# Performance work log

Measured on AMD Instinct MI355X. Metric: run time of the kernel, lower is better.

## Reference

```python
"""Hybrid autoregressive decoder trunk, DEPTH layers with parallel head groups (Hymba-style).

Each layer: RMSNorm -> one combined input projection whose columns are partitioned among
  (A) differential attention (4 heads, ALiBi, causal, swept in 128-query blocks),
  (B) sliding-window GQA (window 128) with learned per-head sinks and ALiBi, banded blocks,
  (C) RWKV-7 time mixing (token shift, data-dependent decay, generalized delta-rule state),
-> per-group outputs concatenated (512 + 512 + 1024 = D_MODEL) -> one output projection -> residual add;
then RMSNorm -> SwiGLU FFN -> residual add. One final RMSNorm.
Input x: (BATCH, SEQ, D_MODEL) float32. Output: (BATCH, SEQ, D_MODEL).
"""
import math
import jax, jax.numpy as jnp
from jax import lax
import numpy as np

D_MODEL = 2048
BATCH = 1
SEQ = 8192
DEPTH = 4

DIFF_HEADS = 4
DIFF_QK_DIM = 64
DIFF_V_DIM = 2 * DIFF_QK_DIM
DIFF_WIDTH = DIFF_HEADS * DIFF_V_DIM
DIFF_QK_COLS = DIFF_HEADS * 2 * DIFF_QK_DIM
SWA_Q_HEADS = 8
SWA_KV_HEADS = 2
SWA_GROUP = SWA_Q_HEADS // SWA_KV_HEADS
SWA_HEAD_DIM = 64
SWA_WINDOW = 128
SWA_WIDTH = SWA_Q_HEADS * SWA_HEAD_DIM
SWA_KV_COLS = SWA_KV_HEADS * SWA_HEAD_DIM
RWKV_HEADS = 16
RWKV_HEAD_DIM = 64
RWKV_WIDTH = RWKV_HEADS * RWKV_HEAD_DIM
DECAY_LORA = 96
ICLR_LORA = 96
GATE_LORA = 256
RWKV_COLS = 3 * RWKV_WIDTH + DECAY_LORA + ICLR_LORA + GATE_LORA

MIX_WIDTH = DIFF_WIDTH + SWA_WIDTH + RWKV_WIDTH
IN_COLS = 2 * DIFF_QK_COLS + DIFF_WIDTH + SWA_WIDTH + 2 * SWA_KV_COLS + RWKV_COLS
FFN_HIDDEN = (8 * D_MODEL + 3 * 256 - 1) // (3 * 256) * 256

ALIBI_HEADS = DIFF_HEADS + SWA_Q_HEADS
Q_BLOCK = 128
NORM_EPS = 1e-5
RWKV_GN_EPS = 64e-5
NEG_INF = -1e30


def _split(z, sizes):
    out, start = [], 0
    for s in sizes:
        out.append(z[..., start:start + s])
        start += s
    return out


def rms_norm(x, g):
    xf = x.astype(jnp.float32)
    y = xf * lax.rsqrt(jnp.mean(xf * xf, axis=-1, keepdims=True) + NORM_EPS)
    return (y * g.astype(jnp.float32)).astype(x.dtype)


def alibi_slopes():
    idx = jnp.arange(1, ALIBI_HEADS + 1, dtype=jnp.float32)
    m = jnp.exp2(-8.0 * idx / ALIBI_HEADS)
    diff_idx = np.arange(2, ALIBI_HEADS, 3)
    swa_idx = np.setdiff1d(np.arange(ALIBI_HEADS), diff_idx)
    return m[diff_idx], m[swa_idx]


def token_shift(h, mu):
    prev = jnp.pad(h, ((0, 0), (1, 0), (0, 0)))[:, :-1]
    return h + (prev - h) * mu


def diff_attention(q, k, v, lam, lambda_init, subln_g, slopes):
    b, t = q.shape[:2]
    nblk = t // Q_BLOCK
    qf = q.astype(jnp.float32) * (DIFF_QK_DIM ** -0.5)
    kf = k.astype(jnp.float32)
    vf = v.astype(jnp.float32)
    q_blocks = jnp.moveaxis(qf.reshape(b, nblk, Q_BLOCK, DIFF_HEADS, 2, DIFF_QK_DIM), 1, 0)
    kpos = jnp.arange(t)

    def one_block(args):
        q_blk, blk = args
        s = jnp.einsum('bqhcd,bkhcd->bhcqk', q_blk, kf)
        qpos = blk * Q_BLOCK + jnp.arange(Q_BLOCK)
        dist = qpos[:, None] - kpos[None, :]
        s = s - slopes[None, :, None, None, None] * dist.astype(jnp.float32)
        s = jnp.where(dist >= 0, s, NEG_INF)
        p = jax.nn.softmax(s, axis=-1)
        w = p[:, :, 0] - lam * p[:, :, 1]
        return jnp.einsum('bhqk,bkhe->bqhe', w, vf)

    o = lax.map(one_block, (q_blocks, jnp.arange(nblk)))
    o = jnp.moveaxis(o, 0, 1).reshape(b, t, DIFF_HEADS, DIFF_V_DIM)
    o = o * lax.rsqrt(jnp.mean(o * o, axis=-1, keepdims=True) + NORM_EPS)
    o = o * subln_g.astype(jnp.float32) * (1.0 - lambda_init)
    return o.reshape(b, t, DIFF_WIDTH)


def sliding_window_attention(q, k, v, sinks, slopes):
    b, t = q.shape[:2]
    W = SWA_WINDOW
    nb = t // W
    qb = (q.astype(jnp.float32) * (SWA_HEAD_DIM ** -0.5)).reshape(
        b, nb, W, SWA_KV_HEADS, SWA_GROUP, SWA_HEAD_DIM)

    def band(z):
        zb = z.astype(jnp.float32).reshape(b, nb, W, SWA_KV_HEADS, SWA_HEAD_DIM)
        prev = jnp.pad(zb, ((0, 0), (1, 0), (0, 0), (0, 0), (0, 0)))[:, :-1]
        return jnp.concatenate([prev, zb], axis=2)

    kw, vw = band(k), band(v)
    s = jnp.einsum('bnqhgd,bnkhd->bnhgqk', qb, kw)
    i = jnp.arange(W)
    j = jnp.arange(2 * W)
    dist = i[:, None] + W - j[None, :]
    key_abs = jnp.arange(nb)[:, None, None] * W - W + j[None, None, :]
    valid = (dist >= 0) & (dist < W) & (key_abs >= 0)
    bias = -slopes.reshape(SWA_KV_HEADS, SWA_GROUP)[:, :, None, None] * dist.astype(jnp.float32)
    s = jnp.where(valid[None, :, None, None], s + bias, NEG_INF)
    sink = jnp.broadcast_to(
        sinks.astype(jnp.float32).reshape(SWA_KV_HEADS, SWA_GROUP)[None, None, :, :, None, None],
        s.shape[:-1] + (1,))
    p = jax.nn.softmax(jnp.concatenate([s, sink], axis=-1), axis=-1)[..., :-1]
    o = jnp.einsum('bnhgqk,bnkhd->bnqhgd', p, vw)
    return o.reshape(b, t, SWA_WIDTH)


def wkv7_scan(r, w, k, v, a, bvec):
    b, t, H, N = r.shape

    def step(S, inp):
        r_t, w_t, k_t, v_t, a_t, b_t = inp
        sa = jnp.einsum('bhvk,bhk->bhv', S, a_t)
        S = S * w_t[:, :, None, :] + sa[..., None] * b_t[:, :, None, :] + v_t[..., None] * k_t[:, :, None, :]
        return S, jnp.einsum('bhvk,bhk->bhv', S, r_t)

    xs = tuple(jnp.moveaxis(z, 1, 0) for z in (r, w, k, v, a, bvec))
    S0 = jnp.zeros((b, H, N, N), jnp.float32)
    _, y = lax.scan(step, S0, xs)
    return jnp.moveaxis(y, 0, 1)


def rwkv7_time_mix(feats, w0, w2, a0, a2, g2, k_k, k_a, r_k, ln_w, ln_b):
    b, t = feats.shape[:2]
    H, N = RWKV_HEADS, RWKV_HEAD_DIM
    f32 = jnp.float32
    r, k, v, wl, al, gl = _split(feats.astype(f32),
                                 [RWKV_WIDTH] * 3 + [DECAY_LORA, ICLR_LORA, GATE_LORA])
    logw = -jax.nn.softplus(-(w0.astype(f32) + jnp.tanh(wl) @ w2.astype(f32))) - 0.5
    decay = jnp.exp(-jnp.exp(logw))
    a = jax.nn.sigmoid(a0.astype(f32) + al @ a2.astype(f32))
    g = jax.nn.sigmoid(gl) @ g2.astype(f32)

    def hs(z):
        return z.reshape(b, t, H, N)

    kk = hs(k * k_k.astype(f32))
    kk = kk / jnp.maximum(jnp.sqrt(jnp.sum(kk * kk, axis=-1, keepdims=True)), 1e-12)
    k = k * (1.0 + (a - 1.0) * k_a.astype(f32))
    r4, k4, v4, a4 = hs(r), hs(k), hs(v), hs(a)
    y = wkv7_scan(r4, hs(decay), k4, v4, -kk, kk * a4)
    mu = jnp.mean(y, axis=-1, keepdims=True)
    var = jnp.mean(jnp.square(y - mu), axis=-1, keepdims=True)
    y = ((y - mu) * lax.rsqrt(var + RWKV_GN_EPS)).reshape(b, t, RWKV_WIDTH)
    y = y * ln_w.astype(f32) + ln_b.astype(f32)
    bonus = jnp.sum(r4 * k4 * r_k.astype(f32), axis=-1, keepdims=True) * v4
    y = y + bonus.reshape(b, t, RWKV_WIDTH)
    return y * g


def setup_inputs(seed: int = 0) -> dict:
    key = jax.random.key(seed)
    ks = jax.random.split(key, 22)
    f32 = jnp.float32
    L = DEPTH

    def nrm(k, shape, scale):
        return jax.random.normal(k, shape, f32) * scale

    return {
        'x': nrm(ks[0], (BATCH, SEQ, D_MODEL), 1.0),
        'attn_norm_g': 1.0 + nrm(ks[1], (L, D_MODEL), 0.02),
        'w_in': nrm(ks[2], (L, D_MODEL, IN_COLS), D_MODEL ** -0.5),
        'diff_lambda': nrm(ks[3], (L, 4, DIFF_QK_DIM), 0.1),
        'diff_subln_g': 1.0 + nrm(ks[4], (L, DIFF_V_DIM), 0.02),
        'swa_sinks': nrm(ks[5], (L, SWA_Q_HEADS), 0.5),
        'rwkv_mu': jax.random.uniform(ks[6], (L, RWKV_COLS), f32),
        'rwkv_w0': jax.random.uniform(ks[7], (L, RWKV_WIDTH), f32, minval=-5.0, maxval=0.0),
        'rwkv_w2': nrm(ks[8], (L, DECAY_LORA, RWKV_WIDTH), 0.3 * DECAY_LORA ** -0.5),
        'rwkv_a0': nrm(ks[9], (L, RWKV_WIDTH), 0.2),
        'rwkv_a2': nrm(ks[10], (L, ICLR_LORA, RWKV_WIDTH), 0.3 * ICLR_LORA ** -0.5),
        'rwkv_g2': nrm(ks[11], (L, GATE_LORA, RWKV_WIDTH), GATE_LORA ** -0.5),
        'rwkv_k_k': 0.85 + nrm(ks[12], (L, RWKV_WIDTH), 0.02),
        'rwkv_k_a': 1.0 + nrm(ks[13], (L, RWKV_WIDTH), 0.02),
        'rwkv_r_k': nrm(ks[14], (L, RWKV_HEADS, RWKV_HEAD_DIM), 0.1),
        'rwkv_ln_w': 1.0 + nrm(ks[15], (L, RWKV_WIDTH), 0.02),
        'rwkv_ln_b': nrm(ks[16], (L, RWKV_WIDTH), 0.02),
        'w_out': nrm(ks[17], (L, MIX_WIDTH, D_MODEL), MIX_WIDTH ** -0.5),
        'ffn_norm_g': 1.0 + nrm(ks[18], (L, D_MODEL), 0.02),
        'w_gate_up': nrm(ks[19], (L, D_MODEL, 2 * FFN_HIDDEN), D_MODEL ** -0.5),
        'w_down': nrm(ks[20], (L, FFN_HIDDEN, D_MODEL), FFN_HIDDEN ** -0.5),
        'final_norm_g': 1.0 + nrm(ks[21], (D_MODEL,), 0.02),
    }


def reference(x, attn_norm_g, w_in, diff_lambda, diff_subln_g, swa_sinks, rwkv_mu,
              rwkv_w0, rwkv_w2, rwkv_a0, rwkv_a2, rwkv_g2, rwkv_k_k, rwkv_k_a, rwkv_r_k,
              rwkv_ln_w, rwkv_ln_b, w_out, ffn_norm_g, w_gate_up, w_down, final_norm_g):
    b, t, _ = x.shape
    diff_slopes, swa_slopes = alibi_slopes()
    for l in range(DEPTH):
        h = rms_norm(x, attn_norm_g[l])
        proj = h @ w_in[l]
        qa, ka, va, qb, kb, vb, rw = _split(
            proj, [DIFF_QK_COLS, DIFF_QK_COLS, DIFF_WIDTH, SWA_WIDTH, SWA_KV_COLS, SWA_KV_COLS, RWKV_COLS])

        lambda_init = 0.8 - 0.6 * math.exp(-0.3 * l)
        lamv = diff_lambda[l].astype(jnp.float32)
        lam = jnp.exp(jnp.sum(lamv[0] * lamv[1])) - jnp.exp(jnp.sum(lamv[2] * lamv[3])) + lambda_init
        ya = diff_attention(qa.reshape(b, t, DIFF_HEADS, 2, DIFF_QK_DIM),
                            ka.reshape(b, t, DIFF_HEADS, 2, DIFF_QK_DIM),
                            va.reshape(b, t, DIFF_HEADS, DIFF_V_DIM),
                            lam, lambda_init, diff_subln_g[l], diff_slopes)

        yb = sliding_window_attention(qb.reshape(b, t, SWA_Q_HEADS, SWA_HEAD_DIM),
                                      kb.reshape(b, t, SWA_KV_HEADS, SWA_HEAD_DIM),
                                      vb.reshape(b, t, SWA_KV_HEADS, SWA_HEAD_DIM),
                                      swa_sinks[l], swa_slopes)

        feats = token_shift(rw, rwkv_mu[l])
        yc = rwkv7_time_mix(feats, rwkv_w0[l], rwkv_w2[l], rwkv_a0[l], rwkv_a2[l], rwkv_g2[l],
                            rwkv_k_k[l], rwkv_k_a[l], rwkv_r_k[l], rwkv_ln_w[l], rwkv_ln_b[l])

        mix = jnp.concatenate([ya.astype(x.dtype), yb.astype(x.dtype), yc.astype(x.dtype)], axis=-1)
        x = x + mix @ w_out[l]

        h = rms_norm(x, ffn_norm_g[l])
        gate, up = _split(h @ w_gate_up[l], [FFN_HIDDEN, FFN_HIDDEN])
        x = x + (jax.nn.silu(gate) * up) @ w_down[l]
    return rms_norm(x, final_norm_g)
```

## Files before the change

### kernel.hip

```cpp
#include <hip/hip_runtime.h>
#include <hip/hip_cooperative_groups.h>
#include <cstdio>
#include <cstdint>
namespace cg = cooperative_groups;

#define LAS __attribute__((address_space(3)))
typedef unsigned short bf16_t;
typedef short bf16x8 __attribute__((ext_vector_type(8)));
typedef float f32x4 __attribute__((ext_vector_type(4)));
typedef float f32x2 __attribute__((ext_vector_type(2)));
typedef float f32x16 __attribute__((ext_vector_type(16)));
typedef unsigned u32x4 __attribute__((ext_vector_type(4)));
typedef unsigned u32x2 __attribute__((ext_vector_type(2)));
typedef __bf16 bf16x2_t __attribute__((ext_vector_type(2)));

constexpr int M = 8192, DM = 2048, INC = 5824, INCP = 5888, FF = 5632, GU = 11264, RW0 = 2304, RWC = 3520;
constexpr int NL = 4, NCH = 64, CL = 128;
constexpr float EPS = 1e-5f, LOG2E = 1.4426950408889634f;
constexpr float QSC = 0.125f * LOG2E;

constexpr size_t MiB = 1u << 20;
constexpr size_t SZ_WIN = (size_t)INCP * DM * 2, SZ_WOUT = (size_t)DM * DM * 2, SZ_WGU = (size_t)GU * DM * 2, SZ_WDN = (size_t)DM * FF * 2;
constexpr size_t SZ_W2T = 1024 * 128 * 2, SZ_G2T = 1024 * 256 * 2;
constexpr size_t LW_WIN = 0, LW_WOUT = LW_WIN + SZ_WIN, LW_WGU = LW_WOUT + SZ_WOUT, LW_WDN = LW_WGU + SZ_WGU, LW_W2T = LW_WDN + SZ_WDN,
// ... 308 lines not shown
        ss = wave_sum(ss); if (lane < 32) ssqA[(size_t)m * 32 + lane] = lane == 0 ? ss : 0.f; }
}

__device__ __forceinline__ void phase_prep1(KP p, int l, LAS unsigned char* lds, int gw, int NGW, int wave, int lane) {
    const bf16_t* PROJ = (const bf16_t*)(p->ws + WS_PROJ);
    LAS unsigned short* tile = (LAS unsigned short*)(lds + wave * 8448);
    bf16_t* VAT = (bf16_t*)(p->ws + WS_VAT); bf16_t* VBT = (bf16_t*)(p->ws + WS_VBT);
    for (int it = gw; it < 128 * 10; it += NGW) {
        const int tb = it / 10, g = it % 10, t0 = tb * 64; const int cbase = g < 8 ? 1024 + 64 * g : 2176 + 64 * (g - 8);
        bf16_t* dst = g < 8 ? VAT + (size_t)(64 * g) * M : VBT + (size_t)(64 * (g - 8)) * M;
#pragma unroll
        for (int i = 0; i < 8; ++i) { const int row = i * 8 + (lane >> 3), ch = lane & 7; const u32x4 v = *(const u32x4*)(PROJ + (size_t)(t0 + row) * INCP + cbase + 8 * ch);
            LAS unsigned* d = (LAS unsigned*)(tile + row * 66 + 8 * ch); d[0] = v.x; d[1] = v.y; d[2] = v.z; d[3] = v.w; }
        asm volatile("s_waitcnt lgkmcnt(0)" ::: "memory");
#pragma unroll
        for (int i = 0; i < 8; ++i) { const int c = i * 8 + (lane >> 3), tch = lane & 7, j = tch >> 1, hi = tch & 1; unsigned short v[8];
#pragma unroll
            for (int s = 0; s < 8; ++s) v[s] = tile[(16 * j + (s & 3) + 8 * (s >> 2) + 4 * hi) * 66 + c];
            u32x4 o; o.x = v[0] | ((unsigned)v[1] << 16); o.y = v[2] | ((unsigned)v[3] << 16); o.z = v[4] | ((unsigned)v[5] << 16); o.w = v[6] | ((unsigned)v[7] << 16);
            *(u32x4*)(dst + (size_t)c * M + t0 + 16 * j + 8 * hi) = o; }
        asm volatile("s_waitcnt lgkmcnt(0)" ::: "memory");
    }
    const float* mu = p->in[6] + (size_t)l * RWC;
    float* R = (float*)(p->ws + WS_R); float* KR = (float*)(p->ws + WS_KR); float* V = (float*)(p->ws + WS_V);
    bf16_t* AW = (bf16_t*)(p->ws + WS_AW); bf16_t* AA = (bf16_t*)(p->ws + WS_AA); bf16_t* AG = (bf16_t*)(p->ws + WS_AG);
    float knmax = 0.f;
    for (int t = gw; t < M; t += NGW) {
        const bf16_t* cur = PROJ + (size_t)t * INCP + RW0;
        {   const u32x4 kv = *(const u32x4*)(PROJ + (size_t)t * INCP + 512 + 8 * lane);
            float a0 = bflo(kv.x), a1 = bfhi(kv.x), a2 = bflo(kv.y), a3 = bfhi(kv.y), a4 = bflo(kv.z), a5 = bfhi(kv.z), a6 = bflo(kv.w), a7 = bfhi(kv.w);
            float ss = (a0 * a0 + a1 * a1) + (a2 * a2 + a3 * a3) + (a4 * a4 + a5 * a5) + (a6 * a6 + a7 * a7);
            ss += dppm<0xB1>(ss); ss += dppm<0x4E>(ss); ss += dppm<0x141>(ss); knmax = fmaxf(knmax, ss); }
        for (int it = 0; it < 7; ++it) { const int ch = it * 64 + lane; if (ch >= 440) break; const int j0 = ch * 8;
            const u32x4 c4 = *(const u32x4*)(cur + j0); u32x4 p4 = (u32x4){0u, 0u, 0u, 0u}; if (t > 0) p4 = *(const u32x4*)(cur - INCP + j0);
            const f32x4 m0 = *(const f32x4*)(mu + j0), m1 = *(const f32x4*)(mu + j0 + 4);
            float f[8]; const unsigned cw[4] = {c4.x, c4.y, c4.z, c4.w}, pw[4] = {p4.x, p4.y, p4.z, p4.w};
#pragma unroll
            for (int q = 0; q < 4; ++q) { const float c0 = bflo(cw[q]), c1 = bfhi(cw[q]), p0 = bflo(pw[q]), p1 = bfhi(pw[q]);
                const float mu0 = q < 2 ? m0[2 * q] : m1[2 * q - 4], mu1 = q < 2 ? m0[2 * q + 1] : m1[2 * q - 3];
                f[2 * q] = c0 + (p0 - c0) * mu0; f[2 * q + 1] = c1 + (p1 - c1) * mu1; }
            if (j0 < 3072) { float* dstp = (j0 < 1024 ? R + j0 : j0 < 2048 ? KR + (j0 - 1024) : V + (j0 - 2048)) + (size_t)t * 1024;
                *(f32x4*)dstp = (f32x4){f[0], f[1], f[2], f[3]}; *(f32x4*)(dstp + 4) = (f32x4){f[4], f[5], f[6], f[7]}; }
            else { bf16_t* dstp;
                if (j0 < 3168) { dstp = AW + (size_t)t * 128 + (j0 - 3072);
#pragma unroll
                    for (int q = 0; q < 8; ++q) f[q] = tanhf(f[q]); }
                else if (j0 < 3264) { dstp = AA + (size_t)t * 128 + (j0 - 3168); }
                else { dstp = AG + (size_t)t * 256 + (j0 - 3264);
#pragma unroll
                    for (int q = 0; q < 8; ++q) f[q] = sigmoidf_(f[q]); }
                u32x4 o; o.x = cvtpk(f[0], f[1]); o.y = cvtpk(f[2], f[3]); o.z = cvtpk(f[4], f[5]); o.w = cvtpk(f[6], f[7]); *(u32x4*)dstp = o; }
        }
        if (lane < 4) *(u32x4*)(AW + (size_t)t * 128 + 96 + 8 * lane) = (u32x4){0u, 0u, 0u, 0u};
        else if (lane < 8) *(u32x4*)(AA + (size_t)t * 128 + 96 + 8 * (lane - 4)) = (u32x4){0u, 0u, 0u, 0u};
    }
    {   LAS float* kr = (LAS float*)(lds + 8 * 8448);
        if ((lane & 7) == 0) kr[wave * 8 + (lane >> 3)] = knmax;
        __syncthreads();
        if (wave == 0 && lane < 8) { float m = kr[lane];
#pragma unroll
            for (int w2 = 1; w2 < 8; ++w2) m = fmaxf(m, kr[w2 * 8 + lane]);
            ((float*)(p->ws + WS_KNP))[(size_t)(gw >> 3) * 8 + lane] = m; }
        __syncthreads(); }
}

__device__ __forceinline__ void phase_prep2(KP p, int l, int gw, int NGW, int lane) {
    const float* KR = (const float*)(p->ws + WS_KR); const float* A = (const float*)(p->ws + WS_A);
    float* KF = (float*)(p->ws + WS_KF); float* AN = (float*)(p->ws + WS_AN); float* BB = (float*)(p->ws + WS_BB);
    const float* k_k = p->in[12] + l * 1024; const float* k_a = p->in[13] + l * 1024;
    const int c0 = 16 * lane;
    for (int t = gw; t < M; t += NGW) { const size_t o = (size_t)t * 1024 + c0; float n2 = 0.f; f32x4 kkv[4], kr[4], av[4];
#pragma unroll
        for (int q = 0; q < 4; ++q) { kr[q] = *(const f32x4*)(KR + o + 4 * q); av[q] = *(const f32x4*)(A + o + 4 * q); kkv[q] = kr[q] * *(const f32x4*)(k_k + c0 + 4 * q);
            n2 += (kkv[q][0] * kkv[q][0] + kkv[q][1] * kkv[q][1]) + (kkv[q][2] * kkv[q][2] + kkv[q][3] * kkv[q][3]); }
        n2 = quad_sum(n2); const float inv = 1.0f / fmaxf(sqrtf(n2), 1e-12f);
#pragma unroll
        for (int q = 0; q < 4; ++q) { const f32x4 kk = kkv[q] * inv; const f32x4 ka = *(const f32x4*)(k_a + c0 + 4 * q);
            *(f32x4*)(KF + o + 4 * q) = kr[q] * (1.0f + (av[q] - 1.0f) * ka); *(f32x4*)(AN + o + 4 * q) = -kk; *(f32x4*)(BB + o + 4 * q) = kk * av[q]; }
    }
}

template <int MODE>
__device__ __forceinline__ void scan_task(KP p, int l, LAS unsigned char* wl, int c, int h, int lane) {
    constexpr int NR = MODE == 0 ? 3 : (MODE == 1 ? 4 : 5);
    constexpr int SB = 4;
    LAS float* vec = (LAS float*)wl;
    LAS float* ybuf = (LAS float*)(wl + 6 * SB * 256);
    const float* src[5] = {(const float*)(p->ws + WS_DEC), (const float*)(p->ws + WS_KR), (const float*)(p->ws + WS_A), (const float*)(p->ws + WS_V), (const float*)(p->ws + WS_R)};
    const int rb = lane >> 2, cb = lane & 3, t0 = c * CL;
    f32x2 s[4][8];
    if (MODE == 0) {
#pragma unroll
        for (int r = 0; r < 4; ++r)
#pragma unroll
            for (int q = 0; q < 8; ++q) { s[r][q].x = (4 * rb + r == 16 * cb + 2 * q) ? 1.f : 0.f; s[r][q].y = (4 * rb + r == 16 * cb + 2 * q + 1) ? 1.f : 0.f; }
    } else if (MODE == 1) {
#pragma unroll
        for (int r = 0; r < 4; ++r)
#pragma unroll
            for (int q = 0; q < 8; ++q) s[r][q] = (f32x2){0.f, 0.f};
    } else {
        const float* SI = (const float*)(p->ws + WS_SI) + ((size_t)(h * NCH + c)) * 4096;
#pragma unroll
        for (int x = 0; x < 16; ++x) { const f32x4 v = *(const f32x4*)(SI + (16 * cb + x) * 64 + 4 * rb);
#pragma unroll
            for (int r = 0; r < 4; ++r) { if (x & 1) s[r][x >> 1].y = v[r]; else s[r][x >> 1].x = v[r]; } }
    }
    float lnw = 0.f, lnb = 0.f, rk = 0.f;
    if (MODE == 2) { lnw = p->in[15][l * 1024 + 64 * h + lane]; lnb = p->in[16][l * 1024 + 64 * h + lane]; rk = p->in[14][l * 1024 + 64 * h + lane]; }
    const int lst = lane >> 4, lq = lane & 15;
    const f32x4 kk4 = *(const f32x4*)(p->in[12] + l * 1024 + 64 * h + 4 * lq), ka4 = *(const f32x4*)(p->in[13] + l * 1024 + 64 * h + 4 * lq);
    const size_t goff = (size_t)(t0 + lst) * 1024 + 64 * h + 4 * lq;
    f32x4 pre[NR];
#pragma unroll
    for (int v = 0; v < NR; ++v) pre[v] = *(const f32x4*)(src[v] + goff);
    for (int sb = 0; sb < CL / SB; ++sb) {
        {
            const f32x4 kr = pre[1], av = pre[2]; const f32x4 kkv = kr * kk4;
            float n2 = (kkv[0] * kkv[0] + kkv[1] * kkv[1]) + (kkv[2] * kkv[2] + kkv[3] * kkv[3]); n2 = row16_sum(n2);
            const float inv = 1.0f / fmaxf(sqrtf(n2), 1e-12f); const f32x4 kkn = kkv * inv;
            LAS float* vw = vec + lst * 64 + 4 * lq;
            *(LAS f32x4*)(vw + 0 * SB * 64) = pre[0]; *(LAS f32x4*)(vw + 1 * SB * 64) = -kkn; *(LAS f32x4*)(vw + 2 * SB * 64) = kkn * av;
            if (MODE != 0) { *(LAS f32x4*)(vw + 3 * SB * 64) = kr * (1.0f + (av - 1.0f) * ka4); *(LAS f32x4*)(vw + 4 * SB * 64) = pre[3]; }
            if (MODE == 2) *(LAS f32x4*)(vw + 5 * SB * 64) = pre[NR - 1]; }
        if (sb + 1 < CL / SB) {
#pragma unroll
            for (int v = 0; v < NR; ++v) pre[v] = *(const f32x4*)(src[v] + goff + (size_t)(SB * (sb + 1)) * 1024);
        }
#pragma unroll 1
        for (int st = 0; st < SB; ++st) {
            const LAS float* vb = vec + st * 64 + 16 * cb;
            float sa[4];
            {   f32x2 a2[8];
#pragma unroll
                for (int q = 0; q < 4; ++q) { const f32x4 y = *(const LAS f32x4*)(vb + 1 * SB * 64 + 4 * q); a2[2 * q] = (f32x2){y[0], y[1]}; a2[2 * q + 1] = (f32x2){y[2], y[3]}; }
#pragma unroll
                for (int r = 0; r < 4; ++r) { f32x2 a = s[r][0] * a2[0];
#pragma unroll
                    for (int q = 1; q < 8; ++q) a = s[r][q] * a2[q] + a;
                    sa[r] = quad_sum(a.x + a.y); } }
            f32x4 vv = (f32x4){0.f, 0.f, 0.f, 0.f};
            if (MODE != 0) vv = *(const LAS f32x4*)(vec + (4 * SB + st) * 64 + 4 * rb);
#pragma unroll
            for (int q = 0; q < 4; ++q) { const f32x4 w4 = *(const LAS f32x4*)(vb + 0 * SB * 64 + 4 * q), b4 = *(const LAS f32x4*)(vb + 2 * SB * 64 + 4 * q);
                const f32x2 w0 = (f32x2){w4[0], w4[1]}, w1 = (f32x2){w4[2], w4[3]}, b0 = (f32x2){b4[0], b4[1]}, b1 = (f32x2){b4[2], b4[3]};
                if (MODE == 0) {
#pragma unroll
                    for (int r = 0; r < 4; ++r) { s[r][2 * q] = s[r][2 * q] * w0 + b0 * sa[r]; s[r][2 * q + 1] = s[r][2 * q + 1] * w1 + b1 * sa[r]; }
                } else { const f32x4 k4 = *(const LAS f32x4*)(vb + 3 * SB * 64 + 4 * q); const f32x2 k0 = (f32x2){k4[0], k4[1]}, k1 = (f32x2){k4[2], k4[3]};
#pragma unroll
                    for (int r = 0; r < 4; ++r) { s[r][2 * q] = s[r][2 * q] * w0 + (b0 * sa[r] + k0 * vv[r]); s[r][2 * q + 1] = s[r][2 * q + 1] * w1 + (b1 * sa[r] + k1 * vv[r]); }
                } }
            if (MODE == 2) {
                f32x2 r2[8];
#pragma unroll
                for (int q = 0; q < 4; ++q) { const f32x4 x = *(const LAS f32x4*)(vb + 5 * SB * 64 + 4 * q); r2[2 * q] = (f32x2){x[0], x[1]}; r2[2 * q + 1] = (f32x2){x[2], x[3]}; }
                f32x4 yv;
#pragma unroll
                for (int r = 0; r < 4; ++r) { f32x2 a = s[r][0] * r2[0];
#pragma unroll
                    for (int q = 1; q < 8; ++q) a = s[r][q] * r2[q] + a;
                    yv[r] = quad_sum(a.x + a.y); }
                if (cb == 0) *(LAS f32x4*)(ybuf + st * 64 + 4 * rb) = yv;
            }
        }
        if (MODE == 2) {
            const float* G = (const float*)(p->ws + WS_G); bf16_t* MIX = (bf16_t*)(p->ws + WS_MIX);
#pragma unroll 1
            for (int st = 0; st < SB; ++st) { const int t = t0 + SB * sb + st;
                const float y = ybuf[st * 64 + lane]; const float rr = vec[(5 * SB + st) * 64 + lane], kk = vec[(3 * SB + st) * 64 + lane], vv = vec[(4 * SB + st) * 64 + lane];
                const float mean = wave_sum(y) * (1.0f / 64.0f); const float d = y - mean; const float var = wave_sum(d * d) * (1.0f / 64.0f);
                const float bon = wave_sum(rr * kk * rk);
                const float g = G[(size_t)t * 1024 + 64 * h + lane];
                const float o = (d * rsqrtf(var + 64e-5f) * lnw + lnb + bon * vv) * g;
                MIX[(size_t)t * DM + 1024 + 64 * h + lane] = (bf16_t)(cvtpk(o, 0.f) & 0xffff); }
        }
    }
    if (MODE == 0) { float* dst = (float*)(p->ws + WS_PB) + ((size_t)(h * NCH + c)) * 4096;
#pragma unroll
        for (int r = 0; r < 4; ++r)
#pragma unroll
            for (int q = 0; q < 4; ++q) *(f32x4*)(dst + (4 * rb + r) * 64 + 16 * cb + 4 * q) = (f32x4){s[r][2 * q].x, s[r][2 * q].y, s[r][2 * q + 1].x, s[r][2 * q + 1].y}; }
    if (MODE == 1) { float* dst = (float*)(p->ws + WS_UB) + ((size_t)(h * NCH + c)) * 4096;
#pragma unroll
        for (int x = 0; x < 16; ++x) { f32x4 v;
#pragma unroll
            for (int r = 0; r < 4; ++r) v[r] = (x & 1) ? s[r][x >> 1].y : s[r][x >> 1].x;
            *(f32x4*)(dst + (16 * cb + x) * 64 + 4 * rb) = v; } }
}

__device__ __forceinline__ void s2_head(KP p, LAS unsigned char* lds, int h, const int tid) {
    const float* PB = (const float*)(p->ws + WS_PB) + (size_t)h * NCH * 4096; const float* UT = (const float*)(p->ws + WS_UB) + (size_t)h * NCH * 4096;
    float* SI = (float*)(p->ws + WS_SI) + (size_t)h * NCH * 4096;
    const int lane = tid & 63, w = __builtin_amdgcn_readfirstlane(tid >> 6), n = lane & 31, lh = lane >> 5, to = (w >> 1) & 1, ti = w & 1;
    static_assert((NCH - 1) % 3 == 0, "three rotating prefetch buffers");
    if (w >= 4) {
        for (int c = 0; c < NCH - 1; ++c) __syncthreads();
    } else {
        f32x16 sreg, ua, ub, uc2; float pa[32], pb[32], pc2[32];
#pragma unroll
        for (int r = 0; r < 16; ++r) sreg[r] = 0.f;
        const int offu = (32 * to + 4 * lh) * 64 + 32 * ti + n, offp = (4 * lh) * 64 + 32 * to + n;
#define S2_LOAD(CH, U_, P_) do { const int ch_ = (CH) < NCH - 1 ? (CH) : NCH - 2; const float* pb_ = PB + (size_t)ch_ * 4096 + offp; const float* ub_ = UT + (size_t)ch_ * 4096 + offu; \
        _Pragma("unroll") for (int r = 0; r < 16; ++r) { const int cr = ((r & 3) + 8 * (r >> 2)) * 64; U_[r] = ub_[cr]; P_[r] = pb_[cr]; P_[16 + r] = pb_[2048 + cr]; } } while (0)
#define S2_STEP(C, UC_, PC_, UN_, PN_) do { \
        {   float* si = SI + (size_t)(C) * 4096 + offu; \
            _Pragma("unroll") for (int r = 0; r < 16; ++r) si[((r & 3) + 8 * (r >> 2)) * 64] = sreg[r]; } \
        LAS f32x4* ex = (LAS f32x4*)(lds + ((C) & 1) * 16384); \
        _Pragma("unroll") for (int q = 0; q < 4; ++q) ex[(w * 4 + q) * 64 + lane] = (f32x4){sreg[4 * q], sreg[4 * q + 1], sreg[4 * q + 2], sreg[4 * q + 3]}; \
        __syncthreads(); \
        S2_LOAD((C) + 2, UN_, PN_); \
        f32x16 preg; \
        _Pragma("unroll") for (int q = 0; q < 4; ++q) { const f32x4 v = ex[((w ^ 2) * 4 + q) * 64 + lane]; preg[4 * q] = v[0]; preg[4 * q + 1] = v[1]; preg[4 * q + 2] = v[2]; preg[4 * q + 3] = v[3]; } \
// ... 36 lines not shown
#pragma unroll
        for (int j = 0; j < 4; ++j) { const bf16x8 kf = *(const bf16x8*)(Kp + (size_t)qpos * INCP + 16 * j + 8 * hi);
#pragma unroll
            for (int e = 0; e < 8; ++e) { const float qv = bf2f((unsigned short)qf[j][e]), kv = bf2f((unsigned short)kf[e]); qq += qv * qv; qk += qv * kv; } }
        qq = xor32_sum(qq); qk = xor32_sum(qk);
        const float dneed = (sqrtf(qq) * kn - qk + 45.0f) / slope2;
        float kneed = (float)qpos - dneed;
        kneed = fminf(kneed, dppm<0xB1>(kneed)); kneed = fminf(kneed, dppm<0x4E>(kneed)); kneed = fminf(kneed, dppm<0x141>(kneed)); kneed = fminf(kneed, dppm<0x140>(kneed));
        LAS float* red = (LAS float*)(lds + 2 * BUF);
        if ((lane & 15) == 0) red[w * 4 + (lane >> 4)] = kneed;
        __syncthreads();
        float km = red[0];
#pragma unroll
        for (int i = 1; i < 32; ++i) km = fminf(km, red[i]);
        const int ktw = km <= 0.f ? 0 : ((int)km >> 6);
        kt0 = ktw > kt_lo ? ktw : kt_lo;
    }
    const int qlo = q0 + 32 * w, qhi = qlo + 31;
    f32x16 o[DV / 32];
#pragma unroll
    for (int d = 0; d < DV / 32; ++d)
#pragma unroll
        for (int r = 0; r < 16; ++r) o[d][r] = 0.f;
    float mrun = -1e30f, lsum = 0.f;
    const int krow = tid >> 3, kch = tid & 7;
    u32x4 kreg, vreg[NVL];
    if (kt0 <= kt1) {   const int k0 = 64 * kt0; kreg = *(const u32x4*)(Kp + (size_t)(k0 + krow) * INCP + 8 * kch);
#pragma unroll
        for (int i = 0; i < NVL; ++i) { const int idx = tid + 512 * i; vreg[i] = *(const u32x4*)(VT + (size_t)(idx >> 3) * M + k0 + 8 * (idx & 7)); } }
    for (int kt = kt0; kt <= kt1; ++kt) {
        LAS unsigned char* buf = lds + ((kt - kt0) & 1) * BUF;
        *(LAS u32x4*)(buf + krow * KROW + 16 * kch) = kreg;
#pragma unroll
        for (int i = 0; i < NVL; ++i) { const int idx = tid + 512 * i; *(LAS u32x4*)(buf + KTILE + (idx >> 3) * KROW + 16 * (idx & 7)) = vreg[i]; }
        __syncthreads();
        if (kt < kt1) { const int k0 = 64 * (kt + 1); kreg = *(const u32x4*)(Kp + (size_t)(k0 + krow) * INCP + 8 * kch);
#pragma unroll
            for (int i = 0; i < NVL; ++i) { const int idx = tid + 512 * i; vreg[i] = *(const u32x4*)(VT + (size_t)(idx >> 3) * M + k0 + 8 * (idx & 7)); } }
        const int k0 = 64 * kt;
        bool act = k0 <= qhi; if (SWA) act = act && (k0 + 63 >= qlo - 127);
        if (act) {
            f32x16 p0, p1;
            {   const float c0 = slope2 * (float)(k0 + 4 * hi - qpos), c1 = c0 + 32.0f * slope2;
#pragma unroll
                for (int r = 0; r < 16; ++r) { const float cr = (float)((r & 3) + 8 * (r >> 2)); p0[r] = __builtin_fmaf(slope2, cr, c0); p1[r] = __builtin_fmaf(slope2, cr, c1); } }
#pragma unroll
            for (int j = 0; j < 4; ++j) { const bf16x8 a0 = *(const LAS bf16x8*)(buf + r32 * KROW + 32 * j + 16 * hi), a1 = *(const LAS bf16x8*)(buf + (r32 + 32) * KROW + 32 * j + 16 * hi);
                p0 = __builtin_amdgcn_mfma_f32_32x32x16_bf16(a0, qf[j], p0, 0, 0, 0); p1 = __builtin_amdgcn_mfma_f32_32x32x16_bf16(a1, qf[j], p1, 0, 0, 0); }
            bool need_mask = k0 + 63 > qlo; if (SWA) need_mask = need_mask || (qhi - k0 >= 128);
            if (need_mask) {
#pragma unroll
                for (int r = 0; r < 16; ++r) { const int kv = k0 + (r & 3) + 8 * (r >> 2) + 4 * hi; const int d0 = qpos - kv, d1 = d0 - 32;
                    bool ok0 = d0 >= 0, ok1 = d1 >= 0; if (SWA) { ok0 = ok0 && d0 < 128; ok1 = ok1 && d1 < 128; }
                    p0[r] = ok0 ? p0[r] : -1e30f; p1[r] = ok1 ? p1[r] : -1e30f; } }
            float mx = fmaxf(p0[0], p1[0]);
#pragma unroll
            for (int r = 1; r < 16; ++r) mx = fmaxf(mx, fmaxf(p0[r], p1[r]));
            mx = xor32_max(mx);
            if (__builtin_amdgcn_ballot_w64(mx > mrun + 8.0f) != 0ull) {
                const float mnew = fmaxf(mrun, mx), f = exp2f(mrun - mnew); mrun = mnew; lsum *= f;
#pragma unroll
                for (int d = 0; d < DV / 32; ++d)
#pragma unroll
                    for (int r = 0; r < 16; ++r) o[d][r] *= f; }
            float rs = 0.f;
#pragma unroll
            for (int r = 0; r < 16; ++r) { p0[r] = exp2f(p0[r] - mrun); p1[r] = exp2f(p1[r] - mrun); rs += p0[r] + p1[r]; }
            lsum += rs;
            u32x4 pw[4];
            pw[0] = (u32x4){cvtpk(p0[0], p0[1]), cvtpk(p0[2], p0[3]), cvtpk(p0[4], p0[5]), cvtpk(p0[6], p0[7])};
            pw[1] = (u32x4){cvtpk(p0[8], p0[9]), cvtpk(p0[10], p0[11]), cvtpk(p0[12], p0[13]), cvtpk(p0[14], p0[15])};
            pw[2] = (u32x4){cvtpk(p1[0], p1[1]), cvtpk(p1[2], p1[3]), cvtpk(p1[4], p1[5]), cvtpk(p1[6], p1[7])};
            pw[3] = (u32x4){cvtpk(p1[8], p1[9]), cvtpk(p1[10], p1[11]), cvtpk(p1[12], p1[13]), cvtpk(p1[14], p1[15])};
#pragma unroll
            for (int d = 0; d < DV / 32; ++d)
#pragma unroll
                for (int j = 0; j < 4; ++j) { const bf16x8 vf = *(const LAS bf16x8*)(buf + KTILE + (32 * d + r32) * KROW + 32 * j + 16 * hi);
                    o[d] = __builtin_amdgcn_mfma_f32_32x32x16_bf16(vf, __builtin_bit_cast(bf16x8, pw[j]), o[d], 0, 0, 0); }
        }
    }
    lsum = xor32_sum(lsum);
    if (SWA) { lsum += exp2f(sink2 - mrun);
        const float inv = 1.0f / lsum; bf16_t* op = Obf + (size_t)qpos * DM;
#pragma unroll
        for (int d = 0; d < DV / 32; ++d)
#pragma unroll
            for (int g = 0; g < 4; ++g) { u32x2 wv; wv.x = cvtpk(o[d][4 * g] * inv, o[d][4 * g + 1] * inv); wv.y = cvtpk(o[d][4 * g + 2] * inv, o[d][4 * g + 3] * inv);
                *(u32x2*)(op + 32 * d + 8 * g + 4 * hi) = wv; }
    } else { float* op = Of32 + (size_t)qpos * 1024;
#pragma unroll
        for (int d = 0; d < DV / 32; ++d)
#pragma unroll
            for (int g = 0; g < 4; ++g) *(f32x4*)(op + 32 * d + 8 * g + 4 * hi) = (f32x4){o[d][4 * g], o[d][4 * g + 1], o[d][4 * g + 2], o[d][4 * g + 3]};
        if (hi == 0) *(f32x2*)(MLp + (size_t)qpos * 16) = (f32x2){mrun, lsum};
    }
    __syncthreads();
}

__device__ __forceinline__ void phase_diffcombine(KP p, int l, int gw, int NGW, int lane) {
    const float* lamv = p->in[3] + l * 256;
    const float lambda_init = 0.8f - 0.6f * expf(-0.3f * (float)l);
    const float s1 = wave_sum(lamv[lane] * lamv[64 + lane]), s2 = wave_sum(lamv[128 + lane] * lamv[192 + lane]);
    const float lam = expf(s1) - expf(s2) + lambda_init;
    const float* OD = (const float*)(p->ws + WS_OD); const float* ML = (const float*)(p->ws + WS_ML); bf16_t* MIX = (bf16_t*)(p->ws + WS_MIX);
    const int h = lane >> 4, d0 = (lane & 15) * 8;
// ... 109 lines not shown
        {   FRESH(); LAS unsigned char* wl = lds + wave * 14336;
#ifndef DUP57
#define DUP57 1
#endif
            for (int rep = 0; rep < DUP57; ++rep) for (int it = gw; it < 2 * NCH * 16; it += NGW) { const int mode = it & 1, ch = it >> 1, c = ch % NCH, h = ch / NCH;
                if (mode == 0) scan_task<0>(p, l, wl, c, h, lane); else scan_task<1>(p, l, wl, c, h, lane); } }
        GSYNC();
#ifndef DUP6
#define DUP6 1
#endif
        for (int rep = 0; rep < DUP6; ++rep) {   if (rep) GSYNC(); FRESH(); PTRS(); LAS int* slot = (LAS int*)(lds + LDS_BYTES - 64);
            LAS float* knl = (LAS float*)(lds + LDS_BYTES - 128);
            {   LAS float* kr = (LAS float*)lds; const float* knp = (const float*)(p->ws + WS_KNP); const int g = tid & 7, part = tid >> 3; float m = 0.f;
                for (int b2 = part; b2 < G; b2 += 64) m = fmaxf(m, knp[(size_t)b2 * 8 + g]);
                kr[part * 8 + g] = m; __syncthreads();
                if (tid < 8) { float mm = kr[tid]; for (int q2 = 1; q2 < 64; ++q2) mm = fmaxf(mm, kr[q2 * 8 + tid]); knl[tid] = mm; }
                __syncthreads(); }
            const float* sinks = p->in[5] + l * 8;
            for (;;) {
                if (tid == 0) *slot = (int)atomicAdd(ctl + 64 * (l + 1) + 16 * rep, 1u);
                __syncthreads();
                const int it = *slot;
                __syncthreads();
                constexpr int NCONV = (l + 1 < NL) ? (CONV_ITEMS + 7) / 8 : 0;
                if (it >= 912 + NCONV) break;
                if (it >= 912) { const int r = 8 * (it - 912) + wave; if (r < CONV_ITEMS) convert_item(p, l + 1, r, (LAS float*)(lds + wave * 16384), lane); continue; }
                if (it < 16) {
#ifndef NO_S2
                    s2_head(p, lds, it, tid);
#endif
                }
                else if (it < 656) { const int d = it - 16, h = 3 - d / 160, u = d % 160, c = u & 1, v = u >> 1; int qb, seg;
                    if (v < 32) { qb = 31 - (v >> 2); seg = v & 3; } else if (v < 56) { const int w2 = v - 32; qb = 23 - w2 / 3; seg = w2 % 3; }
                    else if (v < 72) { const int w2 = v - 56; qb = 15 - (w2 >> 1); seg = w2 & 1; } else { qb = 79 - v; seg = 0; }
                    const float slope2 = exp2f(-2.0f * (float)(h + 1)) * LOG2E;
                    const float kn = sqrtf(knl[h * 2 + c]);
                    const int kt1 = 4 * qb + 3, klo = 32 * seg, khi = (klo + 31 < kt1) ? klo + 31 : kt1;
                    attn_unit<128, false>(lds, PROJ + h * 128 + c * 64, PROJ + 512 + h * 128 + c * 64, (const bf16_t*)(p->ws + WS_VAT) + (size_t)(h * 128) * M, slope2, qb * 256, 0.f,
                                          (float*)(p->ws + WS_OD) + (size_t)seg * M * 1024 + h * 256 + c * 128, (float*)(p->ws + WS_ML) + (size_t)seg * M * 16 + h * 4 + c * 2, nullptr, tid, klo, khi, kn); }
                else { const int s = it - 656, hq = s & 7, qb = s >> 3;
                    const int aidx = (hq >> 1) * 3 + (hq & 1);
                    const float slope2 = exp2f(-8.0f * (float)(aidx + 1) / 12.0f) * LOG2E;
                    const int q0 = qb * 256;
                    attn_unit<64, true>(lds, PROJ + 1536 + hq * 64, PROJ + 2048 + (hq >> 2) * 64, (const bf16_t*)(p->ws + WS_VBT) + (size_t)((hq >> 2) * 64) * M, slope2, q0, sinks[hq] * LOG2E,
                                        nullptr, nullptr, MIX + 512 + hq * 64, tid, q0 >= 128 ? (q0 - 128) / 64 : 0, (q0 + 255) / 64, 0.f); }
            } }
        GSYNC();
        {   FRESH(); LAS unsigned char* wl = lds + wave * 14336;
            for (int rep = 0; rep < DUP57; ++rep) for (int it = gw; it < NCH * 16; it += NGW) { const int c = it % NCH, h = it / NCH; scan_task<2>(p, l, wl, c, h, lane); }
            phase_diffcombine(p, l, gw, NGW, lane); }
        GSYNC();
        {   FRESH(); PTRS(); pg8::Gemm g{MIX, (const bf16_t*)(wb + LW_WOUT), M, DM, DM}; pg8::StaticOrder S; S.init(M, DM, G, bx);
            pg8::EpiResid E{p->out, XB, ssqB};
            pg8::gemm_phase<pg8::EpiResid, pg8::StaticOrder, true, true>(lds, g, S, E, tid); }
        GSYNC();
        for (int rep = 0; rep < DUP1; ++rep) {   if (rep) GSYNC(); FRESH(); PTRS(); pg8::Gemm g{XB, (const bf16_t*)(wb + LW_WGU), M, GU, DM}; pg8::StaticOrder S; S.init(M, GU, G, bx);
            pg8::EpiSwiGLU E{H, ssqB};
            pg8::gemm_phase<pg8::EpiSwiGLU, pg8::StaticOrder, true, true>(lds, g, S, E, tid); }
        GSYNC();
        {   FRESH(); PTRS(); pg8::Gemm g{H, (const bf16_t*)(wb + LW_WDN), M, DM, FF}; pg8::StaticOrder S; S.init(M, DM, G, bx);
            pg8::EpiResid E{p->out, XB, ssqA};
            pg8::gemm_phase<pg8::EpiResid, pg8::StaticOrder, true, true>(lds, g, S, E, tid); }
        GSYNC();
    }

__global__ void __launch_bounds__(512, 2) fwd_megakernel(Params p_unused) {
    extern __shared__ __attribute__((aligned(16))) unsigned char lds_raw[];
    LAS unsigned char* lds = (LAS unsigned char*)lds_raw;
    cg::grid_group grid = cg::this_grid();
    const int wave0 = __builtin_amdgcn_readfirstlane((int)threadIdx.x >> 6);
    if (threadIdx.x < 16) ((LAS unsigned*)(lds + LDS_BYTES - 64))[threadIdx.x] = 0u;
    if (threadIdx.x == 0) xb_add((unsigned*)(p_unused.ws + WS_CTL) + 4096 + XB_XCNT(xb_xcc_id()), 1u);
    __syncthreads();
// ... 37 lines not shown
```

Baseline: 5.896 ms.

## Fuse token shift into RWKV scan, double-buffer scan loads, move SWA after scan

The RWKV prep phase no longer writes float32 R/KR/V buffers. The scan task now reads the bf16 projection directly and applies the token shift itself, double-buffering its per-step loads and staging the gate in LDS. The sliding-window attention and weight-conversion work items move from the attention work queue into the scan phase's tail, using a second atomic counter, which rebalances load across phases. Attention softmax switches to a relative running-max scheme with the raw exp2 builtin, which drops one subtraction per element. The cost is more LDS per wave for the scan and extra per-step bf16 unpacking.

New measurement: 5.660 ms. -4.0%, faster.

```diff
diff --git a/kernel.hip b/kernel.hip
--- a/kernel.hip
+++ b/kernel.hip
@@ -354,7 +354,6 @@
         asm volatile("s_waitcnt lgkmcnt(0)" ::: "memory");
     }
     const float* mu = p->in[6] + (size_t)l * RWC;
-    float* R = (float*)(p->ws + WS_R); float* KR = (float*)(p->ws + WS_KR); float* V = (float*)(p->ws + WS_V);
     bf16_t* AW = (bf16_t*)(p->ws + WS_AW); bf16_t* AA = (bf16_t*)(p->ws + WS_AA); bf16_t* AG = (bf16_t*)(p->ws + WS_AG);
     float knmax = 0.f;
     for (int t = gw; t < M; t += NGW) {
@@ -363,7 +362,7 @@
             float a0 = bflo(kv.x), a1 = bfhi(kv.x), a2 = bflo(kv.y), a3 = bfhi(kv.y), a4 = bflo(kv.z), a5 = bfhi(kv.z), a6 = bflo(kv.w), a7 = bfhi(kv.w);
             float ss = (a0 * a0 + a1 * a1) + (a2 * a2 + a3 * a3) + (a4 * a4 + a5 * a5) + (a6 * a6 + a7 * a7);
             ss += dppm<0xB1>(ss); ss += dppm<0x4E>(ss); ss += dppm<0x141>(ss); knmax = fmaxf(knmax, ss); }
-        for (int it = 0; it < 7; ++it) { const int ch = it * 64 + lane; if (ch >= 440) break; const int j0 = ch * 8;
+        if (lane < 56) { const int j0 = 3072 + 8 * lane;
             const u32x4 c4 = *(const u32x4*)(cur + j0); u32x4 p4 = (u32x4){0u, 0u, 0u, 0u}; if (t > 0) p4 = *(const u32x4*)(cur - INCP + j0);
             const f32x4 m0 = *(const f32x4*)(mu + j0), m1 = *(const f32x4*)(mu + j0 + 4);
             float f[8]; const unsigned cw[4] = {c4.x, c4.y, c4.z, c4.w}, pw[4] = {p4.x, p4.y, p4.z, p4.w};
@@ -371,20 +370,16 @@
             for (int q = 0; q < 4; ++q) { const float c0 = bflo(cw[q]), c1 = bfhi(cw[q]), p0 = bflo(pw[q]), p1 = bfhi(pw[q]);
                 const float mu0 = q < 2 ? m0[2 * q] : m1[2 * q - 4], mu1 = q < 2 ? m0[2 * q + 1] : m1[2 * q - 3];
                 f[2 * q] = c0 + (p0 - c0) * mu0; f[2 * q + 1] = c1 + (p1 - c1) * mu1; }
-            if (j0 < 3072) { float* dstp = (j0 < 1024 ? R + j0 : j0 < 2048 ? KR + (j0 - 1024) : V + (j0 - 2048)) + (size_t)t * 1024;
-                *(f32x4*)dstp = (f32x4){f[0], f[1], f[2], f[3]}; *(f32x4*)(dstp + 4) = (f32x4){f[4], f[5], f[6], f[7]}; }
-            else { bf16_t* dstp;
-                if (j0 < 3168) { dstp = AW + (size_t)t * 128 + (j0 - 3072);
-#pragma unroll
-                    for (int q = 0; q < 8; ++q) f[q] = tanhf(f[q]); }
-                else if (j0 < 3264) { dstp = AA + (size_t)t * 128 + (j0 - 3168); }
-                else { dstp = AG + (size_t)t * 256 + (j0 - 3264);
-#pragma unroll
-                    for (int q = 0; q < 8; ++q) f[q] = sigmoidf_(f[q]); }
-                u32x4 o; o.x = cvtpk(f[0], f[1]); o.y = cvtpk(f[2], f[3]); o.z = cvtpk(f[4], f[5]); o.w = cvtpk(f[6], f[7]); *(u32x4*)dstp = o; }
-        }
-        if (lane < 4) *(u32x4*)(AW + (size_t)t * 128 + 96 + 8 * lane) = (u32x4){0u, 0u, 0u, 0u};
-        else if (lane < 8) *(u32x4*)(AA + (size_t)t * 128 + 96 + 8 * (lane - 4)) = (u32x4){0u, 0u, 0u, 0u};
+            bf16_t* dstp;
+            if (j0 < 3168) { dstp = AW + (size_t)t * 128 + (j0 - 3072);
+#pragma unroll
+                for (int q = 0; q < 8; ++q) f[q] = tanhf(f[q]); }
+            else if (j0 < 3264) { dstp = AA + (size_t)t * 128 + (j0 - 3168); }
+            else { dstp = AG + (size_t)t * 256 + (j0 - 3264);
+#pragma unroll
+                for (int q = 0; q < 8; ++q) f[q] = sigmoidf_(f[q]); }
+            u32x4 o; o.x = cvtpk(f[0], f[1]); o.y = cvtpk(f[2], f[3]); o.z = cvtpk(f[4], f[5]); o.w = cvtpk(f[6], f[7]); *(u32x4*)dstp = o; }
+        else { const int e = lane - 56; if (e < 4) *(u32x4*)(AW + (size_t)t * 128 + 96 + 8 * e) = (u32x4){0u, 0u, 0u, 0u}; else *(u32x4*)(AA + (size_t)t * 128 + 96 + 8 * (e - 4)) = (u32x4){0u, 0u, 0u, 0u}; }
     }
     {   LAS float* kr = (LAS float*)(lds + 8 * 8448);
         if ((lane & 7) == 0) kr[wave * 8 + (lane >> 3)] = knmax;
@@ -414,11 +409,11 @@
 
 template <int MODE>
 __device__ __forceinline__ void scan_task(KP p, int l, LAS unsigned char* wl, int c, int h, int lane) {
-    constexpr int NR = MODE == 0 ? 3 : (MODE == 1 ? 4 : 5);
+    constexpr int NPV = MODE == 0 ? 1 : (MODE == 1 ? 2 : 3);
     constexpr int SB = 4;
     LAS float* vec = (LAS float*)wl;
-    LAS float* ybuf = (LAS float*)(wl + 6 * SB * 256);
-    const float* src[5] = {(const float*)(p->ws + WS_DEC), (const float*)(p->ws + WS_KR), (const float*)(p->ws + WS_A), (const float*)(p->ws + WS_V), (const float*)(p->ws + WS_R)};
+    LAS float* ybuf = (LAS float*)(wl + 7 * SB * 256);
+    const float* DECp = (const float*)(p->ws + WS_DEC); const float* Ap = (const float*)(p->ws + WS_A); const bf16_t* PROJ = (const bf16_t*)(p->ws + WS_PROJ);
     const int rb = lane >> 2, cb = lane & 3, t0 = c * CL;
     f32x2 s[4][8];
     if (MODE == 0) {
@@ -443,22 +438,29 @@
     const int lst = lane >> 4, lq = lane & 15;
     const f32x4 kk4 = *(const f32x4*)(p->in[12] + l * 1024 + 64 * h + 4 * lq), ka4 = *(const f32x4*)(p->in[13] + l * 1024 + 64 * h + 4 * lq);
     const size_t goff = (size_t)(t0 + lst) * 1024 + 64 * h + 4 * lq;
-    f32x4 pre[NR];
-#pragma unroll
-    for (int v = 0; v < NR; ++v) pre[v] = *(const f32x4*)(src[v] + goff);
+    const int pvo[3] = {1024, 2048, 0};
+    f32x4 mu4[NPV];
+#pragma unroll
+    for (int v = 0; v < NPV; ++v) mu4[v] = *(const f32x4*)(p->in[6] + (size_t)l * RWC + pvo[v] + 64 * h + 4 * lq);
+    const bf16_t* pj = PROJ + (size_t)(t0 + lst) * INCP + RW0 + 64 * h + 4 * lq;
+    const float* Gp = (const float*)(p->ws + WS_G);
+    struct Pre { f32x4 dec, a, g; u32x2 cur[NPV], prv[NPV]; };
+    Pre pA, pB;
+#define SCAN_LOAD(P_, SBI) do { if ((SBI) < CL / SB) { const size_t ro = (size_t)(SB * (SBI)); P_.dec = *(const f32x4*)(DECp + goff + ro * 1024); P_.a = *(const f32x4*)(Ap + goff + ro * 1024); \
+        if constexpr (MODE == 2) P_.g = *(const f32x4*)(Gp + goff + ro * 1024); \
+        const bool first = (t0 + (int)ro + lst) == 0; \
+        _Pragma("unroll") for (int v = 0; v < NPV; ++v) { P_.cur[v] = *(const u32x2*)(pj + ro * INCP + pvo[v]); P_.prv[v] = first ? (u32x2){0u, 0u} : *(const u32x2*)(pj + ro * INCP + pvo[v] - INCP); } } } while (0)
+#define SCAN_SHIFT(P_, V) ({ const f32x4 c_ = (f32x4){bflo(P_.cur[V].x), bfhi(P_.cur[V].x), bflo(P_.cur[V].y), bfhi(P_.cur[V].y)}, q_ = (f32x4){bflo(P_.prv[V].x), bfhi(P_.prv[V].x), bflo(P_.prv[V].y), bfhi(P_.prv[V].y)}; c_ + (q_ - c_) * mu4[V]; })
+#define SCAN_STAGE(P_) do { const f32x4 kr = SCAN_SHIFT(P_, 0), av = P_.a; const f32x4 kkv = kr * kk4; \
+        float n2 = (kkv[0] * kkv[0] + kkv[1] * kkv[1]) + (kkv[2] * kkv[2] + kkv[3] * kkv[3]); n2 = row16_sum(n2); \
+        const float inv = 1.0f / fmaxf(sqrtf(n2), 1e-12f); const f32x4 kkn = kkv * inv; \
+        LAS float* vw = vec + lst * 64 + 4 * lq; \
+        *(LAS f32x4*)(vw + 0 * SB * 64) = P_.dec; *(LAS f32x4*)(vw + 1 * SB * 64) = -kkn; *(LAS f32x4*)(vw + 2 * SB * 64) = kkn * av; \
+        if constexpr (MODE != 0) { *(LAS f32x4*)(vw + 3 * SB * 64) = kr * (1.0f + (av - 1.0f) * ka4); *(LAS f32x4*)(vw + 4 * SB * 64) = SCAN_SHIFT(P_, 1); } \
+        if constexpr (MODE == 2) { *(LAS f32x4*)(vw + 5 * SB * 64) = SCAN_SHIFT(P_, 2); *(LAS f32x4*)(vw + 6 * SB * 64) = P_.g; } } while (0)
+    SCAN_LOAD(pA, 0); SCAN_LOAD(pB, 1);
     for (int sb = 0; sb < CL / SB; ++sb) {
-        {
-            const f32x4 kr = pre[1], av = pre[2]; const f32x4 kkv = kr * kk4;
-            float n2 = (kkv[0] * kkv[0] + kkv[1] * kkv[1]) + (kkv[2] * kkv[2] + kkv[3] * kkv[3]); n2 = row16_sum(n2);
-            const float inv = 1.0f / fmaxf(sqrtf(n2), 1e-12f); const f32x4 kkn = kkv * inv;
-            LAS float* vw = vec + lst * 64 + 4 * lq;
-            *(LAS f32x4*)(vw + 0 * SB * 64) = pre[0]; *(LAS f32x4*)(vw + 1 * SB * 64) = -kkn; *(LAS f32x4*)(vw + 2 * SB * 64) = kkn * av;
-            if (MODE != 0) { *(LAS f32x4*)(vw + 3 * SB * 64) = kr * (1.0f + (av - 1.0f) * ka4); *(LAS f32x4*)(vw + 4 * SB * 64) = pre[3]; }
-            if (MODE == 2) *(LAS f32x4*)(vw + 5 * SB * 64) = pre[NR - 1]; }
-        if (sb + 1 < CL / SB) {
-#pragma unroll
-            for (int v = 0; v < NR; ++v) pre[v] = *(const f32x4*)(src[v] + goff + (size_t)(SB * (sb + 1)) * 1024);
-        }
+        if (sb & 1) { SCAN_STAGE(pB); SCAN_LOAD(pB, sb + 2); } else { SCAN_STAGE(pA); SCAN_LOAD(pA, sb + 2); }
 #pragma unroll 1
         for (int st = 0; st < SB; ++st) {
             const LAS float* vb = vec + st * 64 + 16 * cb;
@@ -497,13 +499,13 @@
             }
         }
         if (MODE == 2) {
-            const float* G = (const float*)(p->ws + WS_G); bf16_t* MIX = (bf16_t*)(p->ws + WS_MIX);
+            bf16_t* MIX = (bf16_t*)(p->ws + WS_MIX);
 #pragma unroll 1
             for (int st = 0; st < SB; ++st) { const int t = t0 + SB * sb + st;
                 const float y = ybuf[st * 64 + lane]; const float rr = vec[(5 * SB + st) * 64 + lane], kk = vec[(3 * SB + st) * 64 + lane], vv = vec[(4 * SB + st) * 64 + lane];
                 const float mean = wave_sum(y) * (1.0f / 64.0f); const float d = y - mean; const float var = wave_sum(d * d) * (1.0f / 64.0f);
                 const float bon = wave_sum(rr * kk * rk);
-                const float g = G[(size_t)t * 1024 + 64 * h + lane];
+                const float g = vec[(6 * SB + st) * 64 + lane];
                 const float o = (d * rsqrtf(var + 64e-5f) * lnw + lnb + bon * vv) * g;
                 MIX[(size_t)t * DM + 1024 + 64 * h + lane] = (bf16_t)(cvtpk(o, 0.f) & 0xffff); }
         }
@@ -521,6 +523,9 @@
             *(f32x4*)(dst + (16 * cb + x) * 64 + 4 * rb) = v; } }
 }
 
+#undef SCAN_LOAD
+#undef SCAN_SHIFT
+#undef SCAN_STAGE
 __device__ __forceinline__ void s2_head(KP p, LAS unsigned char* lds, int h, const int tid) {
     const float* PB = (const float*)(p->ws + WS_PB) + (size_t)h * NCH * 4096; const float* UT = (const float*)(p->ws + WS_UB) + (size_t)h * NCH * 4096;
     float* SI = (float*)(p->ws + WS_SI) + (size_t)h * NCH * 4096;
@@ -603,7 +608,7 @@
     for (int d = 0; d < DV / 32; ++d)
 #pragma unroll
         for (int r = 0; r < 16; ++r) o[d][r] = 0.f;
-    float mrun = -1e30f, lsum = 0.f;
+    float mrun = 0.f, lsum = 0.f;
     const int krow = tid >> 3, kch = tid & 7;
     u32x4 kreg, vreg[NVL];
     if (kt0 <= kt1) {   const int k0 = 64 * kt0; kreg = *(const u32x4*)(Kp + (size_t)(k0 + krow) * INCP + 8 * kch);
@@ -622,7 +627,7 @@
         bool act = k0 <= qhi; if (SWA) act = act && (k0 + 63 >= qlo - 127);
         if (act) {
             f32x16 p0, p1;
-            {   const float c0 = slope2 * (float)(k0 + 4 * hi - qpos), c1 = c0 + 32.0f * slope2;
+            {   const float c0 = slope2 * (float)(k0 + 4 * hi - qpos) - mrun, c1 = c0 + 32.0f * slope2;
 #pragma unroll
                 for (int r = 0; r < 16; ++r) { const float cr = (float)((r & 3) + 8 * (r >> 2)); p0[r] = __builtin_fmaf(slope2, cr, c0); p1[r] = __builtin_fmaf(slope2, cr, c1); } }
 #pragma unroll
@@ -638,15 +643,17 @@
 #pragma unroll
             for (int r = 1; r < 16; ++r) mx = fmaxf(mx, fmaxf(p0[r], p1[r]));
             mx = xor32_max(mx);
-            if (__builtin_amdgcn_ballot_w64(mx > mrun + 8.0f) != 0ull) {
-                const float mnew = fmaxf(mrun, mx), f = exp2f(mrun - mnew); mrun = mnew; lsum *= f;
-#pragma unroll
-                for (int d = 0; d < DV / 32; ++d)
-#pragma unroll
-                    for (int r = 0; r < 16; ++r) o[d][r] *= f; }
+            if (__builtin_amdgcn_ballot_w64(mx > 8.0f) != 0ull) {
+                const float d = fmaxf(mx, 0.f), f = __builtin_amdgcn_exp2f(-d); mrun += d; lsum *= f;
+#pragma unroll
+                for (int r = 0; r < 16; ++r) { p0[r] -= d; p1[r] -= d; }
+#pragma unroll
+                for (int dd = 0; dd < DV / 32; ++dd)
+#pragma unroll
+                    for (int r = 0; r < 16; ++r) o[dd][r] *= f; }
             float rs = 0.f;
 #pragma unroll
-            for (int r = 0; r < 16; ++r) { p0[r] = exp2f(p0[r] - mrun); p1[r] = exp2f(p1[r] - mrun); rs += p0[r] + p1[r]; }
+            for (int r = 0; r < 16; ++r) { p0[r] = __builtin_amdgcn_exp2f(p0[r]); p1[r] = __builtin_amdgcn_exp2f(p1[r]); rs += p0[r] + p1[r]; }
             lsum += rs;
             u32x4 pw[4];
             pw[0] = (u32x4){cvtpk(p0[0], p0[1]), cvtpk(p0[2], p0[3]), cvtpk(p0[4], p0[5]), cvtpk(p0[6], p0[7])};
@@ -661,7 +668,7 @@
         }
     }
     lsum = xor32_sum(lsum);
-    if (SWA) { lsum += exp2f(sink2 - mrun);
+    if (SWA) { lsum += __builtin_amdgcn_exp2f(sink2 - mrun);
         const float inv = 1.0f / lsum; bf16_t* op = Obf + (size_t)qpos * DM;
 #pragma unroll
         for (int d = 0; d < DV / 32; ++d)
@@ -817,9 +824,7 @@
                 __syncthreads();
                 const int it = *slot;
                 __syncthreads();
-                constexpr int NCONV = (l + 1 < NL) ? (CONV_ITEMS + 7) / 8 : 0;
-                if (it >= 912 + NCONV) break;
-                if (it >= 912) { const int r = 8 * (it - 912) + wave; if (r < CONV_ITEMS) convert_item(p, l + 1, r, (LAS float*)(lds + wave * 16384), lane); continue; }
+                if (it >= 656) break;
                 if (it < 16) {
 #ifndef NO_S2
                     s2_head(p, lds, it, tid);
@@ -833,17 +838,28 @@
                     const int kt1 = 4 * qb + 3, klo = 32 * seg, khi = (klo + 31 < kt1) ? klo + 31 : kt1;
                     attn_unit<128, false>(lds, PROJ + h * 128 + c * 64, PROJ + 512 + h * 128 + c * 64, (const bf16_t*)(p->ws + WS_VAT) + (size_t)(h * 128) * M, slope2, qb * 256, 0.f,
                                           (float*)(p->ws + WS_OD) + (size_t)seg * M * 1024 + h * 256 + c * 128, (float*)(p->ws + WS_ML) + (size_t)seg * M * 16 + h * 4 + c * 2, nullptr, tid, klo, khi, kn); }
-                else { const int s = it - 656, hq = s & 7, qb = s >> 3;
+            } }
+        GSYNC();
+        {   FRESH(); LAS unsigned char* wl = lds + wave * 14336;
+            for (int rep = 0; rep < DUP57; ++rep) for (int it = gw; it < NCH * 16; it += NGW) { const int c = it % NCH, h = it / NCH; scan_task<2>(p, l, wl, c, h, lane); }
+            phase_diffcombine(p, l, gw, NGW, lane);
+            __syncthreads();
+            {   PTRS(); LAS int* slot = (LAS int*)(lds + LDS_BYTES - 64); const float* sinks = p->in[5] + l * 8;
+                constexpr int NCONV = (l + 1 < NL) ? (CONV_ITEMS + 7) / 8 : 0;
+                for (;;) {
+                    if (tid == 0) *slot = 656 + (int)atomicAdd(ctl + 64 * (l + 1) + 32, 1u);
+                    __syncthreads();
+                    const int it = *slot;
+                    __syncthreads();
+                    if (it >= 912 + NCONV) break;
+                    if (it >= 912) { const int r = 8 * (it - 912) + wave; if (r < CONV_ITEMS) convert_item(p, l + 1, r, (LAS float*)(lds + wave * 16384), lane); continue; }
+                { const int s = it - 656, hq = s & 7, qb = s >> 3;
                     const int aidx = (hq >> 1) * 3 + (hq & 1);
                     const float slope2 = exp2f(-8.0f * (float)(aidx + 1) / 12.0f) * LOG2E;
                     const int q0 = qb * 256;
                     attn_unit<64, true>(lds, PROJ + 1536 + hq * 64, PROJ + 2048 + (hq >> 2) * 64, (const bf16_t*)(p->ws + WS_VBT) + (size_t)((hq >> 2) * 64) * M, slope2, q0, sinks[hq] * LOG2E,
                                         nullptr, nullptr, MIX + 512 + hq * 64, tid, q0 >= 128 ? (q0 - 128) / 64 : 0, (q0 + 255) / 64, 0.f); }
-            } }
-        GSYNC();
-        {   FRESH(); LAS unsigned char* wl = lds + wave * 14336;
-            for (int rep = 0; rep < DUP57; ++rep) for (int it = gw; it < NCH * 16; it += NGW) { const int c = it % NCH, h = it / NCH; scan_task<2>(p, l, wl, c, h, lane); }
-            phase_diffcombine(p, l, gw, NGW, lane); }
+                } } }
         GSYNC();
         {   FRESH(); PTRS(); pg8::Gemm g{MIX, (const bf16_t*)(wb + LW_WOUT), M, DM, DM}; pg8::StaticOrder S; S.init(M, DM, G, bx);
             pg8::EpiResid E{p->out, XB, ssqB};
```
